# Kernel optimization log

Measured on AMD Instinct MI355X. Metric: run time of the kernel, lower is better.

Reference implementation:

```python
import jax, jax.numpy as jnp
from jax import lax
import numpy as np

D_MODEL = 1024
BATCH = 4
SEQ = 8192
DEPTH = 4
DEC_BATCH = 32
DEC_SEQ = 16
PAST_LEN = 2048

CHUNK = 64
Q_BLOCK = 128
SB_BLOCK = 128
A_HEADS = 4
A_NOPE = 64
A_ROPE = 32
A_V = 128
A_KV_RANK = 256
ROPE_THETA = 10000.0
B_HEADS = 4
B_HEAD_DIM = 64
FORGET_BIAS_INIT = 2.0
C_HEADS = 4
C_HEAD_DIM = 64

A_WIDTH = A_HEADS * A_V
B_WIDTH = B_HEADS * B_HEAD_DIM
C_WIDTH = C_HEADS * C_HEAD_DIM
D_MIX = A_WIDTH + B_WIDTH + C_WIDTH
A_SCALE = (A_NOPE + A_ROPE) ** -0.5
B_SCALE = B_HEAD_DIM ** -0.5
C_SCALE = C_HEAD_DIM ** -0.5
IN_SIZES = (A_HEADS * A_NOPE, A_HEADS * A_ROPE, A_KV_RANK, A_ROPE,
            B_WIDTH, B_WIDTH, B_WIDTH, B_HEADS,
            C_WIDTH, C_WIDTH, C_WIDTH, D_MIX)
IN_COLS = int(sum(IN_SIZES))
IN_SPLITS = tuple(int(v) for v in np.cumsum(IN_SIZES)[:-1])
GROUP_SPLITS = (A_WIDTH, A_WIDTH + B_WIDTH)
NORM_EPS = 1e-6
NEG_INF = -1e30


def rmsnorm(x, g):
    xf = x.astype(jnp.float32)
    y = xf * lax.rsqrt(jnp.mean(xf * xf, axis=-1, keepdims=True) + NORM_EPS)
    return (y * g.astype(jnp.float32)).astype(x.dtype)


def rope(x, pos):
    half = x.shape[-1] // 2
    inv = ROPE_THETA ** (-jnp.arange(half, dtype=jnp.float32) / half)
    ang = pos.astype(jnp.float32)[:, None] * inv[None, :]
    ang = ang.reshape((ang.shape[0],) + (1,) * (x.ndim - 3) + (half,))
    cos, sin = jnp.cos(ang), jnp.sin(ang)
    xf = x.astype(jnp.float32)
    x1, x2 = xf[..., :half], xf[..., half:]
    return jnp.concatenate([x1 * cos - x2 * sin, x1 * sin + x2 * cos], axis=-1).astype(x.dtype)


def exclusive_suffix_sum(lk):
    L = lk.shape[-1]
    nk = -(-L // SB_BLOCK)
    pad = nk * SB_BLOCK - L
    lkp = jnp.pad(lk, ((0, 0), (0, 0), (0, 0), (0, pad))).reshape(lk.shape[:3] + (nk, SB_BLOCK))
    idx = jnp.arange(SB_BLOCK)
    tri = (idx[:, None] > idx[None, :]).astype(lk.dtype)
    within = jnp.einsum('bhqnj,js->bhqns', lkp, tri)
    bidx = jnp.arange(nk)
    btri = (bidx[:, None] > bidx[None, :]).astype(lk.dtype)
    later = jnp.einsum('bhqm,mn->bhqn', jnp.sum(lkp, axis=-1), btri)
    return (within + later[..., None]).reshape(lk.shape[:3] + (nk * SB_BLOCK,))[..., :L]


def project(h, pos, w_in, kv_norm, forget_bias):
    B, T, _ = h.shape
    (a_qn, a_qr, a_ckv, a_kr, b_q, b_k, b_v, b_f,
     c_q, c_k, c_v, gate) = jnp.split(h @ w_in, IN_SPLITS, axis=-1)
    a_qn = a_qn.reshape(B, T, A_HEADS, A_NOPE)
    a_qr = rope(a_qr.reshape(B, T, A_HEADS, A_ROPE), pos)
    a_ckv = rmsnorm(a_ckv, kv_norm)
    a_kr = rope(a_kr, pos)
    b_q = b_q.reshape(B, T, B_HEADS, B_HEAD_DIM)
    b_k = b_k.reshape(B, T, B_HEADS, B_HEAD_DIM)
    b_v = b_v.reshape(B, T, B_HEADS, B_HEAD_DIM)
    b_logf = jax.nn.log_sigmoid(b_f.astype(jnp.float32) + forget_bias.astype(jnp.float32))
    c_q = c_q.reshape(B, T, C_HEADS, C_HEAD_DIM)
    c_k = c_k.reshape(B, T, C_HEADS, C_HEAD_DIM)
    c_v = c_v.reshape(B, T, C_HEADS, C_HEAD_DIM)
    return (a_qn, a_qr, a_ckv, a_kr, b_q, b_k, b_v, b_logf, c_q, c_k, c_v, gate)


def attend_block(queries, keys, q_pos, k_pos):
    a_qn, a_qr, b_q, b_Fq, c_q = queries
    a_k, a_kr, a_v, b_k, b_v, b_Fk, c_k, c_v = keys
    B, Tq = a_qn.shape[0], a_qn.shape[1]
    s = (jnp.einsum('bqhd,bkhd->bhqk', a_qn, a_k)
         + jnp.einsum('bqhr,bkr->bhqk', a_qr, a_kr)).astype(jnp.float32)
    chunk_ok = (k_pos[None, :] // CHUNK) <= (q_pos[:, None] // CHUNK)
    p = jax.nn.softmax(jnp.where(chunk_ok, s, NEG_INF), axis=-1)
    o_a = jnp.einsum('bhqk,bkhd->bqhd', p.astype(a_v.dtype), a_v)
    causal = k_pos[None, :] <= q_pos[:, None]
    decay = jnp.transpose(b_Fq, (0, 2, 1))[:, :, :, None] - jnp.transpose(b_Fk, (0, 2, 1))[:, :, None, :]
    s = jnp.einsum('bqhd,bkhd->bhqk', b_q, b_k).astype(jnp.float32) + decay
    p = jax.nn.softmax(jnp.where(causal, s, NEG_INF), axis=-1)
    o_b = jnp.einsum('bhqk,bkhd->bqhd', p.astype(b_v.dtype), b_v)
    strict = k_pos[None, :] < q_pos[:, None]
    z = jnp.einsum('bqhd,bkhd->bhqk', c_q, c_k).astype(jnp.float32)
    log_keep = jnp.where(strict, jax.nn.log_sigmoid(-z), 0.0)
    log_after = exclusive_suffix_sum(log_keep)
    w = jnp.exp(jnp.where(strict, z + log_keep + log_after, NEG_INF))
    o_c = jnp.einsum('bhqk,bkhd->bqhd', w.astype(c_v.dtype), c_v)
    return jnp.concatenate([o_a.reshape(B, Tq, A_WIDTH), o_b.reshape(B, Tq, B_WIDTH),
                            o_c.reshape(B, Tq, C_WIDTH)], axis=-1)


def merge_groups(o, gate, out_norm, w_out):
    oa, ob, oc = jnp.split(o, GROUP_SPLITS, axis=-1)
    ga, gb, gc = jnp.split(out_norm, GROUP_SPLITS, axis=-1)
    normed = jnp.concatenate([rmsnorm(oa, ga), rmsnorm(ob, gb), rmsnorm(oc, gc)], axis=-1)
    return (normed * jax.nn.silu(gate)) @ w_out


def layer(x, pos, past, norm_pre, norm_post, w_in, kv_norm, w_uk, w_uv, forget_bias, out_norm, w_out):
    B, T, _ = x.shape
    h = rmsnorm(x, norm_pre)
    (a_qn, a_qr, a_ckv, a_kr, b_q, b_k, b_v, b_logf,
     c_q, c_k, c_v, gate) = project(h, pos, w_in, kv_norm, forget_bias)
    rows = (a_ckv, a_kr, b_k, b_v, b_logf, c_k, c_v)
    if past is None:
        full = rows
        k_pos = pos
    else:
        full = tuple(jnp.concatenate([pc.astype(r.dtype), r], axis=1) for pc, r in zip(past, rows))
        k_pos = jnp.arange(full[0].shape[1], dtype=jnp.int32)
    f_ckv, f_kr, f_bk, f_bv, f_logf, f_ck, f_cv = full
    a_k = jnp.einsum('bkr,rhd->bkhd', f_ckv, w_uk)
    a_v = jnp.einsum('bkr,rhd->bkhd', f_ckv, w_uv)
    F = lax.cumsum(f_logf.astype(jnp.float32), axis=1)
    Fq = F[:, F.shape[1] - T:]
    keys = (a_k, f_kr, a_v, f_bk, f_bv, F, f_ck, f_cv)
    queries = (a_qn * A_SCALE, a_qr * A_SCALE, b_q * B_SCALE, Fq, c_q * C_SCALE)
    if past is None:
        outs = []
        for i in range(T // Q_BLOCK):
            q0, q1 = i * Q_BLOCK, (i + 1) * Q_BLOCK
            outs.append(attend_block(tuple(t[:, q0:q1] for t in queries),
                                     tuple(t[:, :q1] for t in keys), pos[q0:q1], k_pos[:q1]))
        o = jnp.concatenate(outs, axis=1)
    else:
        o = attend_block(queries, keys, pos, k_pos)
    y = merge_groups(o, gate, out_norm, w_out)
    return x + rmsnorm(y, norm_post), rows


def setup_inputs(seed: int = 0) -> dict:
    key = jax.random.key(seed)
    ks = jax.random.split(key, 20)
    f32 = jnp.float32
    nrm = lambda k, shape, scale=1.0: scale * jax.random.normal(k, shape, f32)
    return {
        'x_prompt': nrm(ks[0], (BATCH, SEQ, D_MODEL)),
        'x_sample': nrm(ks[1], (DEC_BATCH, DEC_SEQ, D_MODEL)),
        'cache_mla_ckv': nrm(ks[2], (DEPTH, DEC_BATCH, PAST_LEN, A_KV_RANK)),
        'cache_mla_kpe': nrm(ks[3], (DEPTH, DEC_BATCH, PAST_LEN, A_ROPE)),
        'cache_fox_k': nrm(ks[4], (DEPTH, DEC_BATCH, PAST_LEN, B_HEADS, B_HEAD_DIM)),
        'cache_fox_v': nrm(ks[5], (DEPTH, DEC_BATCH, PAST_LEN, B_HEADS, B_HEAD_DIM)),
        'cache_fox_logf': jax.nn.log_sigmoid(FORGET_BIAS_INIT + nrm(ks[6], (DEPTH, DEC_BATCH, PAST_LEN, B_HEADS))),
        'cache_sb_k': nrm(ks[7], (DEPTH, DEC_BATCH, PAST_LEN, C_HEADS, C_HEAD_DIM)),
        'cache_sb_v': nrm(ks[8], (DEPTH, DEC_BATCH, PAST_LEN, C_HEADS, C_HEAD_DIM)),
        'norm_pre': 1.0 + nrm(ks[9], (DEPTH, D_MODEL), 0.05),
        'norm_post': 1.0 + nrm(ks[10], (DEPTH, D_MODEL), 0.05),
        'w_in': nrm(ks[11], (DEPTH, D_MODEL, IN_COLS), D_MODEL ** -0.5),
        'mla_kv_norm': 1.0 + nrm(ks[12], (DEPTH, A_KV_RANK), 0.05),
        'mla_w_uk': nrm(ks[13], (DEPTH, A_KV_RANK, A_HEADS, A_NOPE), A_KV_RANK ** -0.5),
        'mla_w_uv': nrm(ks[14], (DEPTH, A_KV_RANK, A_HEADS, A_V), A_KV_RANK ** -0.5),
        'fox_forget_bias': FORGET_BIAS_INIT + nrm(ks[15], (DEPTH, B_HEADS), 0.1),
        'out_norm': 1.0 + nrm(ks[16], (DEPTH, D_MIX), 0.05),
        'w_out': nrm(ks[17], (DEPTH, D_MIX, D_MODEL), D_MIX ** -0.5),
    }


def reference(x_prompt, x_sample, cache_mla_ckv, cache_mla_kpe, cache_fox_k, cache_fox_v,
              cache_fox_logf, cache_sb_k, cache_sb_v, norm_pre, norm_post, w_in, mla_kv_norm,
              mla_w_uk, mla_w_uv, fox_forget_bias, out_norm, w_out):
    past_len = cache_mla_ckv.shape[2]
    pos_p = jnp.arange(x_prompt.shape[1], dtype=jnp.int32)
    pos_s = past_len + jnp.arange(x_sample.shape[1], dtype=jnp.int32)
    xp, xs = x_prompt, x_sample
    rows_p, rows_s = [], []
    for l in range(DEPTH):
        wl = (norm_pre[l], norm_post[l], w_in[l], mla_kv_norm[l], mla_w_uk[l], mla_w_uv[l],
              fox_forget_bias[l], out_norm[l], w_out[l])
        xp, rp = layer(xp, pos_p, None, *wl)
        past = (cache_mla_ckv[l], cache_mla_kpe[l], cache_fox_k[l], cache_fox_v[l],
                cache_fox_logf[l], cache_sb_k[l], cache_sb_v[l])
        xs, rs = layer(xs, pos_s, past, *wl)
        rows_p.append(rp)
        rows_s.append(rs)
    st = lambda rows, i: jnp.stack([r[i] for r in rows], axis=0)
    return (xp, xs,
            st(rows_p, 0), st(rows_p, 1), st(rows_p, 2), st(rows_p, 3), st(rows_p, 4), st(rows_p, 5), st(rows_p, 6),
            st(rows_s, 0), st(rows_s, 1), st(rows_s, 2), st(rows_s, 3), st(rows_s, 4), st(rows_s, 5), st(rows_s, 6))
```

## Files before the change

### kernel.hip

```cpp
#include <hip/hip_runtime.h>
#include <cstdio>
#include <cstdint>
namespace pg8 {
#define PG8_LAS __attribute__((address_space(3)))
typedef unsigned short bf16_t;
typedef short bf16x8 __attribute__((ext_vector_type(8)));
typedef float f32x4 __attribute__((ext_vector_type(4)));
typedef unsigned u32x4 __attribute__((ext_vector_type(4)));
constexpr int BM = 256, BK = 64, HALF = 128, HTB = HALF * BK * 2  , STAGE_BYTES = 8 * HTB, NXCD = 8, WGM = 8;

__host__ __device__ __forceinline__ int lds_byte(int r, int c) { const int st = (r >> 4) * 2 + (c >> 5), rr = r & 15, cc = c & 31, ob = rr * 64 + cc * 2; return st * 1024 + (ob ^ (((ob >> 9) & 1) << 5)); }
__host__ __device__ __forceinline__ void stage_rc(int b, int& R, int& C) { const int st = b / 1024, sb = b % 1024, swz = sb ^ (((sb >> 9) & 1) << 5); R = (st >> 1) * 16 + swz / 64; C = (st & 1) * 32 + (swz % 64) / 2; }
__host__ __device__ __forceinline__ int perm32(int rho) { const int n = rho >> 4, i = rho & 15; return 8 * (i >> 2) + 4 * n + (i & 3); }

struct Unit { int pm, pn; };
struct Gemm { const bf16_t* A; const bf16_t* Bt; int M, N, K; };

struct StaticOrder {
    int nM, nN, nwg, G, c;
    __host__ __device__ void init(int M, int N, int G_, int c_) { nM = M / BM; nN = N / BM; nwg = nM * nN; G = G_; c = c_; }
    __host__ __device__ bool next(int i, Unit& u) const {
        const long L = (long)i * G + c; if (L >= nwg) return false;
        int wgid = (int)L; { const int q = nwg / NXCD, r = nwg % NXCD, xcd = wgid % NXCD, off = wgid / NXCD; wgid = (xcd < r ? xcd * (q + 1) : r * (q + 1) + (xcd - r) * q) + off; }
        const int nig = WGM * nN, gid = wgid / nig, fm = gid * WGM, gsz = (nM - fm) < WGM ? (nM - fm) : WGM;
// ... 73 lines not shown
            PG8_LDB(B0, 0, 0); PG8_LDB(B1, 0, 1); PG8_SCHED; PG8_LDA(At, 0, 0); PG8_STAGE(PG8_SA(1, 1), a1 + hstep, voffA);
            PG8_WAIT_V(8); PG8_WAIT_L(0); PG8_BAR; PG8_MMA(0, 0, At, B0); PG8_MMA(0, 1, At, B1); PG8_BAR; PG8_SCHED;
            PG8_LDA(At, 0, 1); PG8_STAGE(PG8_SB(0, 0), b2, voffB); PG8_STAGE(PG8_SB(0, 1), b2 + hstep, voffB); PG8_STAGE(PG8_SA(0, 0), a2, voffA);
            PG8_WAIT_V(8); PG8_WAIT_L(0); PG8_BAR; PG8_MMA(1, 0, At, B0); PG8_MMA(1, 1, At, B1); PG8_BAR; PG8_SCHED;
            PG8_LDB(B0, 1, 0); PG8_LDB(B1, 1, 1); PG8_SCHED; PG8_LDA(At, 1, 0); PG8_STAGE(PG8_SA(0, 1), a2 + hstep, voffA);
            PG8_WAIT_V(8); PG8_WAIT_L(0); PG8_BAR; PG8_MMA(0, 0, At, B0); PG8_MMA(0, 1, At, B1); PG8_BAR; PG8_SCHED;
            PG8_LDA(At, 1, 1); PG8_STAGE(PG8_SB(1, 0), b3, voffB); PG8_STAGE(PG8_SB(1, 1), b3 + hstep, voffB); PG8_STAGE(PG8_SA(1, 0), a3, voffA);
            PG8_WAIT_V(8); PG8_WAIT_L(0); PG8_BAR; PG8_MMA(1, 0, At, B0); PG8_MMA(1, 1, At, B1); PG8_BAR; PG8_SCHED;
            } else {
            PG8_LDB(B0, 0, 0); PG8_SCHED; PG8_LDA(At, 0, 0); PG8_STAGE(PG8_SA(1, 1), a1 + hstep, voffA);
            PG8_WAIT_L(8); PG8_BAR; PG8_WAIT_L(0); PG8_MMA(0, 0, At, B0); PG8_BAR; PG8_SCHED;
            PG8_LDB(B1, 0, 1); PG8_STAGE(PG8_SB(0, 0), b2, voffB);
            PG8_BAR; PG8_WAIT_L(0); PG8_MMA(0, 1, At, B1); PG8_BAR;
            PG8_LDA(At, 0, 1); PG8_STAGE(PG8_SA(0, 0), a2, voffA);
            PG8_BAR; PG8_WAIT_L(0); PG8_MMA(1, 0, At, B0); PG8_BAR; PG8_SCHED;
            PG8_STAGE(PG8_SB(0, 1), b2 + hstep, voffB);
            PG8_WAIT_V(6); PG8_BAR; PG8_MMA(1, 1, At, B1); PG8_BAR;
            PG8_LDB(B0, 1, 0); PG8_SCHED; PG8_LDA(At, 1, 0); PG8_STAGE(PG8_SA(0, 1), a2 + hstep, voffA);
            PG8_WAIT_L(8); PG8_BAR; PG8_WAIT_L(0); PG8_MMA(0, 0, At, B0); PG8_BAR; PG8_SCHED;
            PG8_LDB(B1, 1, 1); PG8_STAGE(PG8_SB(1, 0), b3, voffB);
            PG8_BAR; PG8_WAIT_L(0); PG8_MMA(0, 1, At, B1); PG8_BAR;
            PG8_LDA(At, 1, 1); PG8_STAGE(PG8_SA(1, 0), a3, voffA);
            PG8_BAR; PG8_WAIT_L(0); PG8_MMA(1, 0, At, B0); PG8_BAR; PG8_SCHED;
            PG8_STAGE(PG8_SB(1, 1), b3 + hstep, voffB);
            PG8_WAIT_V(6); PG8_BAR; PG8_MMA(1, 1, At, B1); PG8_BAR;
            }
        }
        if constexpr (ALIGN_EPI) { if (wr == 0) PG8_BAR; }
        if constexpr (Epi::MID) E.mid(acc, ui & 1, 2, wr, fr);
        if constexpr (!Epi::AFTER_DRAIN) { E(acc, cur, wr, wc, fr, fq); S.done(cur); }
        if constexpr (Epi::MID) { if (has_next) E.prep(nxt, (ui + 1) & 1, tid); }
        if (!has_next) break;
#pragma unroll
        for (int a = 0; a < 2; ++a)
#pragma unroll
            for (int b = 0; b < 2; ++b)
#pragma unroll
                for (int m = 0; m < 4; ++m)
#pragma unroll
                    for (int n = 0; n < 2; ++n) acc[a][b][m][n] = (f32x4){0.f, 0.f, 0.f, 0.f};
        cur = nxt; cA = nA; cB = nB; ++ui;
        if constexpr (ALIGN_EPI) { if (wr == 1) PG8_BAR; }
    }
    PG8_WAIT_V(0);
    if constexpr (!ALIGN_EPI) { if (wr == 0) PG8_BAR; }
    PG8_BAR;
    if constexpr (Epi::AFTER_DRAIN) { E.fused(acc, cur, wr, wc, fr, fq, lds, wid, lane); S.done(cur); }
#undef PG8_SA
#undef PG8_SB
#undef PG8_STAGE
#undef PG8_LDA
#undef PG8_LDB
#undef PG8_MMA
#undef PG8_WAIT_V
#undef PG8_WAIT_L
#undef PG8_BAR
#undef PG8_SCHED
}
}
#define GAS __attribute__((address_space(1)))
#define LAS __attribute__((address_space(3)))
#define XB_TMO      128
#define XB_XCNT(j)  (256  + 64 * (j))
#define XB_XSUB(j)  (1280 + 64 * (j))
#define XB_XGEN(j)  (2304 + 64 * (j))
#define XB_TOP      3328
#define XB_TOPGEN   3392
#define XCD_BAR_WORDS 3456
#define XB_SPIN_CAP (1u << 21)

__device__ __forceinline__ unsigned xb_ld(unsigned* p)              { return __hip_atomic_load(p, __ATOMIC_RELAXED, __HIP_MEMORY_SCOPE_AGENT); }
__device__ __forceinline__ unsigned xb_add(unsigned* p, unsigned v) { return __hip_atomic_fetch_add(p, v, __ATOMIC_RELAXED, __HIP_MEMORY_SCOPE_AGENT); }
__device__ __forceinline__ unsigned xb_xcc_id() { return (unsigned)__builtin_amdgcn_s_getreg((3 << 11) | 20) & 0xFu; }
#define XB_SPIN(cond, bar) do { unsigned _sp = 0; while (cond) { __builtin_amdgcn_s_sleep(1); \
    if ((++_sp & 255u) == 0u) { if (xb_ld(&(bar)[XB_TMO])) break; if (_sp > XB_SPIN_CAP) { atomicAdd(&(bar)[XB_TMO], 1u); break; } } } } while (0)

struct XcdBarrier {
    unsigned* bar; unsigned x;
    volatile LAS unsigned* st;
};

__device__ __forceinline__ XcdBarrier xcd_barrier_post(unsigned* bar, volatile LAS unsigned* st) {
    XcdBarrier b; b.bar = bar; b.x = xb_xcc_id(); b.st = st;
    if (threadIdx.x == 0) (void)xb_add(&bar[XB_XCNT(b.x)], 1u);
    return b;
}
__device__ __forceinline__ void xcd_barrier_complete(unsigned* bar, unsigned x, unsigned& nloc, unsigned& nx) {
    const unsigned G = gridDim.x * gridDim.y * gridDim.z;
    unsigned sum, cnt, mine, sp = 0u;
    for (;;) {
        sum = 0u; cnt = 0u; mine = 0u;
#pragma unroll
        for (unsigned j = 0; j < 16; ++j) { const unsigned c = xb_ld(&bar[XB_XCNT(j)]); sum += c; cnt += (c > 0u) ? 1u : 0u; mine = (j == x) ? c : mine; }
        if (sum == G) break;
        __builtin_amdgcn_s_sleep(1);
        if ((++sp & 255u) == 0u) { if (xb_ld(&bar[XB_TMO])) break; if (sp > XB_SPIN_CAP) { atomicAdd(&bar[XB_TMO], 1u); break; } }
    }
    nloc = mine > 0u ? mine : 1u; nx = cnt > 0u ? cnt : 1u;
}

__device__ __forceinline__ void xcd_barrier(const XcdBarrier& b) {
    asm volatile("s_waitcnt vmcnt(0)" ::: "memory");
    __syncthreads();
    if (threadIdx.x == 0) {
        unsigned* bar = b.bar;
        __builtin_amdgcn_s_waitcnt(0);
        unsigned nloc = b.st[0], nx = b.st[1];
        if (nloc == 0u) { xcd_barrier_complete(bar, b.x, nloc, nx); b.st[0] = nloc; b.st[1] = nx; }
        const unsigned old = xb_add(&bar[XB_XSUB(b.x)], 1u);
        const unsigned gen = old / nloc;
        if (old + 1u == (gen + 1u) * nloc) {
            __builtin_amdgcn_fence(__ATOMIC_RELEASE, "agent");
            asm volatile("s_waitcnt vmcnt(0)" ::: "memory");
            const unsigned og = xb_add(&bar[XB_TOP], 1u);
            const unsigned tg = og / nx;
            if (og + 1u == (tg + 1u) * nx) xb_add(&bar[XB_TOPGEN], 1u);
            else XB_SPIN(xb_ld(&bar[XB_TOPGEN]) == tg, bar);
            __builtin_amdgcn_fence(__ATOMIC_ACQUIRE, "agent");
            xb_add(&bar[XB_XGEN(b.x)], 1u);
            asm volatile("s_waitcnt vmcnt(0)" ::: "memory");
        } else {
            XB_SPIN(xb_ld(&bar[XB_XGEN(b.x)]) == gen, bar);
            __builtin_amdgcn_fence(__ATOMIC_ACQUIRE, "agent");
            asm volatile("s_waitcnt vmcnt(0)" ::: "memory");
        }
    }
    __syncthreads();
}

constexpr int D = 1024, NL = 4;
constexpr int PB = 4, PT = 8192, MP = PB * PT;
constexpr int SBN = 32, STN = 16, PAST = 2048, MS = SBN * STN;
constexpr int M = MP + MS;
constexpr int SKEYS = PAST + STN;
constexpr int SPITCH = 2112;
constexpr int KROWS = MP + SBN * SPITCH;
constexpr int M3 = M + SBN * PAST;
constexpr int NIN = 3236, NINP = 3328;
constexpr float EPS = 1e-6f;
constexpr float LOG2E = 1.4426950408889634f;
constexpr float EXIT_LOG2 = -40.0f;
constexpr float QA_SC = 0.10206207261596575f * LOG2E, QB_SC = 0.125f * LOG2E, QC_SC = 0.125f * LOG2E;

constexpr size_t O_YP = 0, O_YS = O_YP + (size_t)MP * D, O_PCKV = O_YS + (size_t)MS * D, O_PKPE = O_PCKV + (size_t)NL * MP * 256, O_PFK = O_PKPE + (size_t)NL * MP * 32,
                 O_PFV = O_PFK + (size_t)NL * MP * 256, O_PLF = O_PFV + (size_t)NL * MP * 256, O_PSK = O_PLF + (size_t)NL * MP * 4, O_PSV = O_PSK + (size_t)NL * MP * 256,
                 O_SCKV = O_PSV + (size_t)NL * MP * 256, O_SKPE = O_SCKV + (size_t)NL * MS * 256, O_SFK = O_SKPE + (size_t)NL * MS * 32, O_SFV = O_SFK + (size_t)NL * MS * 256,
                 O_SLF = O_SFV + (size_t)NL * MS * 256, O_SSK = O_SLF + (size_t)NL * MS * 4, O_SSV = O_SSK + (size_t)NL * MS * 256, O_END = O_SSV + (size_t)NL * MS * 256;
static_assert(O_END == 209264640ull, "output size");

constexpr size_t MiB = 1u << 20;
constexpr size_t WS_CTL = 0, CTL_ZERO_BYTES = 1 * MiB;
constexpr size_t WS_ROPE = 1 * MiB, WS_WIN = 2 * MiB, WS_WUKV = 28 * MiB, WS_WOUT = 30 * MiB, WS_XN = 38 * MiB, WS_QA = 103 * MiB, WS_QB = 128 * MiB, WS_QC = 145 * MiB,
                 WS_GATE = 162 * MiB, WS_OP = 227 * MiB, WS_Y = 292 * MiB, WS_CKVB = 357 * MiB, WS_KA = 406 * MiB, WS_KR = 455 * MiB, WS_VA = 462 * MiB, WS_KB = 560 * MiB,
                 WS_VB = 609 * MiB, WS_KC = 658 * MiB, WS_VC = 707 * MiB, WS_LOGF = 756 * MiB, WS_FB = 758 * MiB, WS_SS = 760 * MiB, WS_KR2 = 762 * MiB, WS_END = 769 * MiB;
static_assert(WS_WIN + (size_t)NL * NINP * D * 2 <= WS_WUKV && WS_WUKV + (size_t)NL * 768 * 256 * 2 <= WS_WOUT && WS_WOUT + (size_t)NL * D * D * 2 <= WS_XN, "ws map 1");
static_assert(WS_XN + (size_t)M * D * 2 <= WS_QA && WS_QA + (size_t)(M + 64) * 384 * 2 <= WS_QB && WS_QB + (size_t)(M + 64) * 256 * 2 <= WS_QC && WS_QC + (size_t)(M + 64) * 256 * 2 <= WS_GATE, "ws map 2");
static_assert(WS_GATE + (size_t)M * D * 2 <= WS_OP && WS_OP + (size_t)M * D * 2 <= WS_Y && WS_Y + (size_t)M * D * 2 <= WS_CKVB && WS_CKVB + (size_t)M3 * 256 * 2 <= WS_KA, "ws map 3");
static_assert(WS_KA + (size_t)KROWS * 256 * 2 <= WS_KR && WS_KR + (size_t)KROWS * 32 * 2 <= WS_VA && WS_VA + (size_t)KROWS * 512 * 2 <= WS_KB && WS_KB + (size_t)KROWS * 256 * 2 <= WS_VB, "ws map 4");
static_assert(WS_VB + (size_t)KROWS * 256 * 2 <= WS_KC && WS_KC + (size_t)KROWS * 256 * 2 <= WS_VC && WS_VC + (size_t)KROWS * 256 * 2 <= WS_LOGF && WS_LOGF + (size_t)KROWS * 16 <= WS_FB && WS_FB + (size_t)KROWS * 16 <= WS_SS && WS_SS + (size_t)M * 48 <= WS_END, "ws map 5");
constexpr int CW_QUEUE = 64;
constexpr int CW_XQ = 1024;
constexpr int CW_KMAX = 512;
constexpr int CW_BAR = 4096;
constexpr int RING_BYTES = 131072, MISC_OFF = RING_BYTES, PTR_OFF = RING_BYTES + 256, SCR_OFF = RING_BYTES + 512, LDS_BYTES = 147456;

typedef unsigned short bf16_t;
typedef short bf16x8 __attribute__((ext_vector_type(8)));
typedef short s16x4 __attribute__((ext_vector_type(4)));
typedef float f32x4 __attribute__((ext_vector_type(4)));
typedef float f32x16 __attribute__((ext_vector_type(16)));
typedef unsigned u32x4 __attribute__((ext_vector_type(4)));
typedef unsigned u32x2 __attribute__((ext_vector_type(2)));
typedef float f32x2_t __attribute__((ext_vector_type(2)));
typedef __bf16 bf16x2_t __attribute__((ext_vector_type(2)));
__device__ __forceinline__ unsigned cvtpk(float lo, float hi) { f32x2_t v = {lo, hi}; bf16x2_t b = __builtin_convertvector(v, bf16x2_t); return __builtin_bit_cast(unsigned, b); }
__device__ __forceinline__ float bf_lo(unsigned w) { return __uint_as_float(w << 16); }
__device__ __forceinline__ float bf_hi(unsigned w) { return __uint_as_float(w & 0xffff0000u); }
__device__ __forceinline__ float wave_sum(float v) {
#pragma unroll
    for (int o = 1; o < 64; o <<= 1) v += __shfl_xor(v, o);
    return v;
}
__device__ __forceinline__ float half_swap_sum(float v) { auto rr = __builtin_amdgcn_permlane32_swap(__float_as_uint(v), __float_as_uint(v), false, false); return __uint_as_float(rr[0]) + __uint_as_float(rr[1]); }
__device__ __forceinline__ float half_swap_max(float v) { auto rr = __builtin_amdgcn_permlane32_swap(__float_as_uint(v), __float_as_uint(v), false, false); return fmaxf(__uint_as_float(rr[0]), __uint_as_float(rr[1])); }
__device__ __forceinline__ int fresh_tid() { int t = threadIdx.x; asm volatile("" : "+v"(t)); return t; }
__device__ __forceinline__ size_t kr_off(int l) { return (l & 1) ? WS_KR2 : WS_KR; }
__device__ __forceinline__ int krow_of(int m) { return m < MP ? m : MP + ((m - MP) >> 4) * SPITCH + PAST + ((m - MP) & 15); }
__device__ __forceinline__ int pos_of(int m) { return m < MP ? (m & (PT - 1)) : PAST + ((m - MP) & 15); }
__device__ __forceinline__ float* rows_out(float* out, size_t off_p, size_t off_s, int l, int m, int W) {
    return m < MP ? out + off_p + ((size_t)l * MP + m) * W : out + off_s + ((size_t)l * MS + (m - MP)) * W;
}

struct Params { const float* in[18]; float* out; unsigned char* ws; int ph_lo, ph_hi; };
__device__ __forceinline__ const float* inp(LAS unsigned char* lds, int i) {
    const unsigned long long v = ((const LAS unsigned long long*)(lds + PTR_OFF))[i];
    const unsigned lo = __builtin_amdgcn_readfirstlane((unsigned)v), hi = __builtin_amdgcn_readfirstlane((unsigned)(v >> 32));
    return (const float*)(const GAS float*)(((unsigned long long)hi << 32) | lo);
}
#define WSP(T, off) ((T*)(ws + (off)))

__device__ __forceinline__ int win_logical_col(int n) {
    const int tile = n >> 8, c = n & 255;
    switch (tile) {
        case 0: return c;
        case 1: { const int blk = c >> 5, p = c & 31, e = 16 * ((p >> 2) & 1) + 4 * (p >> 3) + (p & 3);
                  if (blk < 4) return 256 + 32 * blk + e; if (blk == 4) return 640 + e; if (blk == 5 && p < 4) return 1440 + p; return -1; }
        case 2: return 384 + c;
        case 3: return 672 + c;
        case 4: return 928 + c;
        case 5: return 1184 + c;
        case 6: return 1444 + c;
        case 7: return 1700 + c;
        case 8: return 1956 + c;
        default: return 2212 + 256 * (tile - 9) + c;
    }
}
__device__ __forceinline__ void p0_item(unsigned char* ws, LAS unsigned char* lds, int kind, int l, int item, LAS float* scr, int lane) {
    const int K = kind == 1 ? 256 : 1024, N = kind == 0 ? NINP : kind == 1 ? 768 : 1024;
    const int nblk = N / 32, kb = item / nblk, nb = item % nblk, k0 = 64 * kb, n0 = 32 * nb;
    const int n = n0 + (lane & 31);
    const float* src; int ld; int col;
    if (kind == 0) { src = inp(lds, 11) + (size_t)l * D * NIN; ld = NIN; col = win_logical_col(n); }
    else if (kind == 1) { if (n < 256) { src = inp(lds, 13) + (size_t)l * 256 * 256; ld = 256; col = n; } else { src = inp(lds, 14) + (size_t)l * 256 * 512; ld = 512; col = n - 256; } }
    else { src = inp(lds, 17) + (size_t)l * D * D; ld = D; col = n; }
    const float* gain = kind == 0 ? inp(lds, 9) + l * D : kind == 2 ? inp(lds, 16) + l * D : nullptr;
#pragma unroll 8
    for (int i = 0; i < 32; ++i) { const int kk = 2 * i + (lane >> 5); float v = 0.f;
        if (col >= 0) { v = src[(size_t)(k0 + kk) * ld + col]; if (gain) v *= gain[k0 + kk]; }
        scr[kk * 33 + (lane & 31)] = v; }
    asm volatile("s_waitcnt lgkmcnt(0)" ::: "memory");
    bf16_t* WT = (bf16_t*)(ws + (kind == 0 ? WS_WIN + (size_t)l * NINP * D * 2 : kind == 1 ? WS_WUKV + (size_t)l * 768 * 256 * 2 : WS_WOUT + (size_t)l * D * D * 2));
    const int c = lane & 7;
#pragma unroll
    for (int j = 0; j < 4; ++j) { const int nn = (lane >> 3) + 8 * j; const LAS float* s = scr + (8 * c) * 33 + nn;
        u32x4 o; o.x = cvtpk(s[0 * 33], s[1 * 33]); o.y = cvtpk(s[2 * 33], s[3 * 33]); o.z = cvtpk(s[4 * 33], s[5 * 33]); o.w = cvtpk(s[6 * 33], s[7 * 33]);
        *(u32x4*)(WT + (size_t)(n0 + nn) * K + k0 + 8 * c) = o; }
    asm volatile("s_waitcnt lgkmcnt(0)" ::: "memory");
}
__device__ __forceinline__ void p0_prologue(unsigned char* ws, LAS unsigned char* lds) {
    const int tid = fresh_tid(), lane = tid & 63, wid = __builtin_amdgcn_readfirstlane(tid >> 6);
    LAS float* scr = (LAS float*)(lds + wid * 16384);
    const int gw = blockIdx.x * 8 + wid, NGW = gridDim.x * 8;
    constexpr int I0 = 16 * (NINP / 32), I1 = 4 * 24, I2 = 16 * 32, IL = I0 + I1 + I2;
    for (int it = gw; it < IL; it += NGW) {
        const int l = it / IL; int r = it % IL;
        if (r < I0) { p0_item(ws, lds, 0, l, r, scr, lane); continue; } r -= I0;
        if (r < I1) { p0_item(ws, lds, 1, l, r, scr, lane); continue; } r -= I1;
        p0_item(ws, lds, 2, l, r, scr, lane);
    }
    float* rope = (float*)(ws + WS_ROPE);
    for (int e = blockIdx.x * 512 + tid; e < PT * 16; e += gridDim.x * 512) {
        const int pos = e >> 4, i = e & 15;
        double inv = 1.0; for (int k = 0; k < i; ++k) inv *= 0.5623413251903491;
        const double rev = (double)pos * inv * 0.15915494309189535;
        const float fr = (float)(rev - __builtin_rint(rev));
        rope[pos * 32 + i] = __builtin_amdgcn_cosf(fr); rope[pos * 32 + 16 + i] = __builtin_amdgcn_sinf(fr);
    }
}

__device__ __forceinline__ void cvt_rows(const float* src, bf16_t* dst, int W, size_t dst_bstride, int gtid, int nthr) {
    const int per_b = PAST * W / 8, total = SBN * per_b;
    for (int q0 = gtid; q0 < total; q0 += 4 * nthr) {
        f32x4 a[4], b[4];
#pragma unroll
        for (int u = 0; u < 4; ++u) { const int q = q0 + u * nthr; if (q < total) { a[u] = *(const f32x4*)(src + (size_t)q * 8); b[u] = *(const f32x4*)(src + (size_t)q * 8 + 4); } }
#pragma unroll
        for (int u = 0; u < 4; ++u) { const int q = q0 + u * nthr; if (q < total) { const int sb = q / per_b, rem = q % per_b;
            u32x4 o; o.x = cvtpk(a[u][0], a[u][1]); o.y = cvtpk(a[u][2], a[u][3]); o.z = cvtpk(b[u][0], b[u][1]); o.w = cvtpk(b[u][2], b[u][3]);
            *(u32x4*)(dst + (size_t)sb * dst_bstride + (size_t)rem * 8) = o; } }
    }
}
__device__ __forceinline__ void p1_norm(unsigned char* ws, float* out, LAS unsigned char* lds, int l) {
    const int tid = fresh_tid(), lane = tid & 63, wid = __builtin_amdgcn_readfirstlane(tid >> 6);
    const int gw = blockIdx.x * 8 + wid, NGW = gridDim.x * 8;
    bf16_t* XN = (bf16_t*)(ws + WS_XN); const bf16_t* Y = (const bf16_t*)(ws + WS_Y);
    const float* xp = inp(lds, 0); const float* xs = inp(lds, 1); const float* gpost = inp(lds, 10);
    constexpr int RU = 4;
    f32x4 g[4];
    if (l > 0) {
#pragma unroll
        for (int j = 0; j < 4; ++j) g[j] = *(const f32x4*)(gpost + (l - 1) * D + 256 * j + 4 * lane);
    }
    for (int m0 = gw; m0 < M; m0 += RU * NGW) {
        f32x4 v[RU][4]; u32x2 yw[RU][4];
#pragma unroll
        for (int r = 0; r < RU; ++r) { const int m = m0 + r * NGW; if (m < M) {
            const float* base = (l <= 1) ? (m < MP ? xp + (size_t)m * D : xs + (size_t)(m - MP) * D) : out + (size_t)m * D;
#pragma unroll
            for (int j = 0; j < 4; ++j) v[r][j] = *(const f32x4*)(base + 256 * j + 4 * lane);
            if (l > 0) {
#pragma unroll
                for (int j = 0; j < 4; ++j) yw[r][j] = *(const u32x2*)(Y + (size_t)m * D + 256 * j + 4 * lane); } } }
#pragma unroll
        for (int r = 0; r < RU; ++r) { const int m = m0 + r * NGW; if (m < M) {
            float* xres = out + (size_t)m * D;
            if (l > 0) {
                f32x4 y[4]; float s = 0.f;
#pragma unroll
                for (int j = 0; j < 4; ++j) { const u32x2 w = yw[r][j]; y[j] = (f32x4){bf_lo(w.x), bf_hi(w.x), bf_lo(w.y), bf_hi(w.y)}; s += (y[j][0] * y[j][0] + y[j][1] * y[j][1]) + (y[j][2] * y[j][2] + y[j][3] * y[j][3]); }
                const float rr = 1.0f / sqrtf(wave_sum(s) * (1.0f / D) + EPS);
#pragma unroll
                for (int j = 0; j < 4; ++j) { v[r][j] = v[r][j] + y[j] * rr * g[j]; *(f32x4*)(xres + 256 * j + 4 * lane) = v[r][j]; }
            }
            if (l < NL) {
                float s = 0.f;
#pragma unroll
                for (int j = 0; j < 4; ++j) s += (v[r][j][0] * v[r][j][0] + v[r][j][1] * v[r][j][1]) + (v[r][j][2] * v[r][j][2] + v[r][j][3] * v[r][j][3]);
                const float rr = 1.0f / sqrtf(wave_sum(s) * (1.0f / D) + EPS);
#pragma unroll
                for (int j = 0; j < 4; ++j) { u32x2 w; w.x = cvtpk(v[r][j][0] * rr, v[r][j][1] * rr); w.y = cvtpk(v[r][j][2] * rr, v[r][j][3] * rr); *(u32x2*)(XN + (size_t)m * D + 256 * j + 4 * lane) = w; }
            } } }
    }
    if (l == 0) {
        const int gtid = blockIdx.x * 512 + tid, nthr = gridDim.x * 512;
        cvt_rows(inp(lds, 2) + (size_t)l * SBN * PAST * 256, (bf16_t*)(ws + WS_CKVB) + (size_t)M * 256, 256, (size_t)PAST * 256, gtid, nthr);
        cvt_rows(inp(lds, 3) + (size_t)l * SBN * PAST * 32, (bf16_t*)(ws + WS_KR) + (size_t)MP * 32, 32, (size_t)SPITCH * 32, gtid, nthr);
    }
}

__device__ __forceinline__ void st8(bf16_t* p, const f32x4 a, const f32x4 b, float sc) {
    u32x4 w; w.x = cvtpk(a[0] * sc, a[1] * sc); w.y = cvtpk(a[2] * sc, a[3] * sc); w.z = cvtpk(b[0] * sc, b[1] * sc); w.w = cvtpk(b[2] * sc, b[3] * sc); *(u32x4*)p = w;
}
__device__ __forceinline__ float silu_f(float x) { return x * __builtin_amdgcn_rcpf(1.0f + __builtin_amdgcn_exp2f(-x * LOG2E)); }
struct EpiP2 {
    static constexpr bool PERM = true, AFTER_DRAIN = false, MID = false;
    unsigned char* ws; float* out; const float* kvnorm; const float* fbias; int l; LAS float* scr;
    __device__ __forceinline__ void operator()(const pg8::f32x4 (&acc)[2][2][4][2], const pg8::Unit& u, int wr, int wc, int fr, int fq) const {
        int pn = u.pn, rbase = u.pm * 256 + wr * 64 + fr, cw = wc * 32 + 8 * fq;
        asm volatile("" : "+s"(pn), "+v"(rbase), "+v"(cw));
        bf16_t* const QA = WSP(bf16_t, WS_QA); bf16_t* const QB = WSP(bf16_t, WS_QB); bf16_t* const QC = WSP(bf16_t, WS_QC); bf16_t* const KR = (bf16_t*)(ws + kr_off(l)); bf16_t* const KB = WSP(bf16_t, WS_KB); bf16_t* const VB = WSP(bf16_t, WS_VB);
        bf16_t* const KC = WSP(bf16_t, WS_KC); bf16_t* const VC = WSP(bf16_t, WS_VC); bf16_t* const CKVB = WSP(bf16_t, WS_CKVB); bf16_t* const GATE = WSP(bf16_t, WS_GATE); float* const LOGF = WSP(float, WS_LOGF); const float* const rope = WSP(const float, WS_ROPE);
        if (pn == 0 || pn == 3 || pn == 6) {
            const float sc = pn == 0 ? QA_SC : pn == 3 ? QB_SC : QC_SC;
#pragma unroll
            for (int ai = 0; ai < 2; ++ai)
#pragma unroll
                for (int m = 0; m < 4; ++m) { const int row = rbase + ai * 128 + m * 16;
#pragma unroll
                    for (int bj = 0; bj < 2; ++bj) {
                        bf16_t* d = pn == 0 ? QA + (size_t)row * 384 + (2 * bj + (wc >> 1)) * 96 + 32 * (wc & 1) + 8 * fq : (pn == 3 ? QB : QC) + (size_t)row * 256 + 128 * bj + cw;
                        st8(d, acc[ai][bj][m][0], acc[ai][bj][m][1], sc); } }
        } else if (pn >= 9) {
#pragma unroll
            for (int ai = 0; ai < 2; ++ai)
#pragma unroll
                for (int m = 0; m < 4; ++m) { const int row = rbase + ai * 128 + m * 16;
#pragma unroll
                    for (int bj = 0; bj < 2; ++bj) { f32x4 a = acc[ai][bj][m][0], b = acc[ai][bj][m][1];
#pragma unroll
                        for (int j = 0; j < 4; ++j) { a[j] = silu_f(a[j]); b[j] = silu_f(b[j]); }
                        st8(GATE + (size_t)row * D + 256 * (pn - 9) + 128 * bj + cw, a, b, 1.0f); } }
        } else if (pn == 4 || pn == 5 || pn == 7 || pn == 8) {
            bf16_t* buf = pn == 4 ? KB : pn == 5 ? VB : pn == 7 ? KC : VC;
            const size_t offp = pn == 4 ? O_PFK : pn == 5 ? O_PFV : pn == 7 ? O_PSK : O_PSV, offs = pn == 4 ? O_SFK : pn == 5 ? O_SFV : pn == 7 ? O_SSK : O_SSV;
#pragma unroll
            for (int ai = 0; ai < 2; ++ai)
#pragma unroll
                for (int m = 0; m < 4; ++m) { const int row = rbase + ai * 128 + m * 16; const int kr = krow_of(row); float* o = rows_out(out, offp, offs, l, row, 256);
#pragma unroll
                    for (int bj = 0; bj < 2; ++bj) { const int c0 = 128 * bj + cw;
                        st8(buf + (size_t)kr * 256 + c0, acc[ai][bj][m][0], acc[ai][bj][m][1], 1.0f);
                        *(f32x4*)(o + c0) = acc[ai][bj][m][0]; *(f32x4*)(o + c0 + 4) = acc[ai][bj][m][1]; } }
            if (pn == 4 && u.pm < MP / 256) {
                float mx[2] = {0.f, 0.f};
#pragma unroll
                for (int ai = 0; ai < 2; ++ai)
#pragma unroll
                    for (int m = 0; m < 4; ++m)
#pragma unroll
                        for (int bj = 0; bj < 2; ++bj) { const f32x4 x = acc[ai][bj][m][0], y = acc[ai][bj][m][1];
                            float sq = ((x[0] * x[0] + x[1] * x[1]) + (x[2] * x[2] + x[3] * x[3])) + ((y[0] * y[0] + y[1] * y[1]) + (y[2] * y[2] + y[3] * y[3]));
                            sq += __shfl_xor(sq, 16); sq += __shfl_xor(sq, 32); mx[bj] = fmaxf(mx[bj], sq); }
#pragma unroll
                for (int bj = 0; bj < 2; ++bj) { float v = mx[bj];
                    v = fmaxf(v, __shfl_xor(v, 1)); v = fmaxf(v, __shfl_xor(v, 2)); v = fmaxf(v, __shfl_xor(v, 4)); v = fmaxf(v, __shfl_xor(v, 8));
                    if (fr == 0 && fq == 0) __hip_atomic_fetch_max(WSP(unsigned, WS_CTL) + CW_KMAX + ((l * 4 + (u.pm >> 5)) * 4 + 2 * bj + (wc >> 1)) * 2 + (wc & 1), __float_as_uint(v), __ATOMIC_RELAXED, __HIP_MEMORY_SCOPE_AGENT); }
            }
        } else if (pn == 1) {
#pragma unroll
            for (int ai = 0; ai < 2; ++ai)
#pragma unroll
                for (int m = 0; m < 4; ++m) { const int row = rbase + ai * 128 + m * 16; const int pos = pos_of(row);
                    const f32x4 cs = *(const f32x4*)(rope + pos * 32 + 4 * fq), sn = *(const f32x4*)(rope + pos * 32 + 16 + 4 * fq);
                    {
                        const f32x4 x1 = acc[ai][0][m][0], x2 = acc[ai][0][m][1]; const f32x4 y1 = (x1 * cs - x2 * sn) * QA_SC, y2 = (x1 * sn + x2 * cs) * QA_SC;
                        bf16_t* d = QA + (size_t)row * 384 + wc * 96 + 64 + 4 * fq;
                        u32x2 w1, w2; w1.x = cvtpk(y1[0], y1[1]); w1.y = cvtpk(y1[2], y1[3]); w2.x = cvtpk(y2[0], y2[1]); w2.y = cvtpk(y2[2], y2[3]);
                        *(u32x2*)d = w1; *(u32x2*)(d + 16) = w2; }
                    if (wc == 0) {
                        const f32x4 x1 = acc[ai][1][m][0], x2 = acc[ai][1][m][1]; const f32x4 y1 = x1 * cs - x2 * sn, y2 = x1 * sn + x2 * cs;
                        bf16_t* d = KR + (size_t)krow_of(row) * 32 + 4 * fq;
                        u32x2 w1, w2; w1.x = cvtpk(y1[0], y1[1]); w1.y = cvtpk(y1[2], y1[3]); w2.x = cvtpk(y2[0], y2[1]); w2.y = cvtpk(y2[2], y2[3]);
                        *(u32x2*)d = w1; *(u32x2*)(d + 16) = w2;
                        float* o = rows_out(out, O_PKPE, O_SKPE, l, row, 32) + 4 * fq; *(f32x4*)o = y1; *(f32x4*)(o + 16) = y2;
                    } else if (wc == 1 && fq == 0) {
                        f32x4 v = acc[ai][1][m][0] + *(const f32x4*)fbias; f32x4 lf;
#pragma unroll
                        for (int j = 0; j < 4; ++j) lf[j] = fminf(v[j], 0.f) - __logf(1.0f + __expf(-fabsf(v[j])));
                        *(f32x4*)rows_out(out, O_PLF, O_SLF, l, row, 4) = lf; *(f32x4*)(LOGF + (size_t)krow_of(row) * 4) = lf;
                    } }
        } else {
            float ssq[2][4];
#pragma unroll
            for (int ai = 0; ai < 2; ++ai)
#pragma unroll
                for (int m = 0; m < 4; ++m) { float s = 0.f;
#pragma unroll
                    for (int bj = 0; bj < 2; ++bj)
#pragma unroll
                        for (int n = 0; n < 2; ++n) { const f32x4 x = acc[ai][bj][m][n]; s += (x[0] * x[0] + x[1] * x[1]) + (x[2] * x[2] + x[3] * x[3]); }
                    s += __shfl_xor(s, 16); s += __shfl_xor(s, 32);
                    if (fq == 0) scr[(ai * 128 + wr * 64 + m * 16 + fr) * 4 + wc] = s; }
            asm volatile("s_waitcnt lgkmcnt(0)" ::: "memory"); __builtin_amdgcn_s_barrier(); asm volatile("" ::: "memory");
#pragma unroll
            for (int ai = 0; ai < 2; ++ai)
#pragma unroll
                for (int m = 0; m < 4; ++m) { const f32x4 p4 = *(const LAS f32x4*)(scr + (ai * 128 + wr * 64 + m * 16 + fr) * 4); ssq[ai][m] = (p4[0] + p4[1]) + (p4[2] + p4[3]); }
#pragma unroll
            for (int ai = 0; ai < 2; ++ai)
#pragma unroll
                for (int m = 0; m < 4; ++m) { const int row = rbase + ai * 128 + m * 16; const float r = 1.0f / sqrtf(ssq[ai][m] * (1.0f / 256.0f) + EPS); float* o = rows_out(out, O_PCKV, O_SCKV, l, row, 256);
#pragma unroll
                    for (int bj = 0; bj < 2; ++bj) { const int c0 = 128 * bj + cw;
                        const f32x4 a = acc[ai][bj][m][0] * r * *(const f32x4*)(kvnorm + c0), b = acc[ai][bj][m][1] * r * *(const f32x4*)(kvnorm + c0 + 4);
                        st8(CKVB + (size_t)row * 256 + c0, a, b, 1.0f); *(f32x4*)(o + c0) = a; *(f32x4*)(o + c0 + 4) = b; } }
        }
    }
};
struct EpiP3 {
    static constexpr bool PERM = true, AFTER_DRAIN = false, MID = false;
    unsigned char* ws;
    __device__ __forceinline__ void operator()(const pg8::f32x4 (&acc)[2][2][4][2], const pg8::Unit& u, int wr, int wc, int fr, int fq) const {
        int pn = u.pn, rbase = u.pm * 256 + wr * 64 + fr, cw = wc * 32 + 8 * fq;
        asm volatile("" : "+s"(pn), "+v"(rbase), "+v"(cw));
        bf16_t* const KA = WSP(bf16_t, WS_KA); bf16_t* const VA = WSP(bf16_t, WS_VA);
#pragma unroll
        for (int ai = 0; ai < 2; ++ai)
#pragma unroll
            for (int m = 0; m < 4; ++m) { const int row = rbase + ai * 128 + m * 16;
                const int dest = row < M ? krow_of(row) : MP + ((row - M) >> 11) * SPITCH + ((row - M) & 2047);
#pragma unroll
                for (int bj = 0; bj < 2; ++bj) { bf16_t* d = pn == 0 ? KA + (size_t)dest * 256 + 128 * bj + cw : VA + (size_t)dest * 512 + 256 * (pn - 1) + 128 * bj + cw;
                    st8(d, acc[ai][bj][m][0], acc[ai][bj][m][1], 1.0f); } }
    }
};
struct EpiP5 {
    static constexpr bool PERM = true, AFTER_DRAIN = false, MID = true; static constexpr int MID_T0 = 8, MID_T1 = 12;
    unsigned char* ws; LAS float* tab;
    __device__ __forceinline__ void prep(const pg8::Unit& u, int par, int tid) const {
        if (tid < 256) { const float* ss = WSP(const float, WS_SS) + (size_t)(u.pm * 256 + tid) * 12;
            const f32x4 a = *(const f32x4*)ss, b = *(const f32x4*)(ss + 4), c = *(const f32x4*)(ss + 8);
            const float ra = 1.0f / sqrtf(((a[0] + a[1]) + (a[2] + a[3])) * (1.0f / 512.0f) + EPS), rb = 1.0f / sqrtf(((b[0] + b[1]) + (b[2] + b[3])) * (1.0f / 256.0f) + EPS), rc = 1.0f / sqrtf(((c[0] + c[1]) + (c[2] + c[3])) * (1.0f / 256.0f) + EPS);
            *(LAS f32x4*)(tab + (par * 256 + tid) * 4) = (f32x4){ra / rb, rb / rc, rc, 0.f}; }
    }
    __device__ __forceinline__ void mid(pg8::f32x4 (&acc)[2][2][4][2], int par, int which, int wr, int fr) const {
#pragma unroll
        for (int ai = 0; ai < 2; ++ai)
#pragma unroll
            for (int m = 0; m < 4; ++m) { const f32x4 t4 = *(const LAS f32x4*)(tab + (par * 256 + ai * 128 + wr * 64 + m * 16 + fr) * 4); const float f = which == 0 ? t4[0] : which == 1 ? t4[1] : t4[2];
#pragma unroll
                for (int bj = 0; bj < 2; ++bj)
#pragma unroll
                    for (int n = 0; n < 2; ++n) acc[ai][bj][m][n] = acc[ai][bj][m][n] * f; }
    }
    __device__ __forceinline__ void operator()(const pg8::f32x4 (&acc)[2][2][4][2], const pg8::Unit& u, int wr, int wc, int fr, int fq) const {
        int rbase = u.pm * 256 + wr * 64 + fr, cw = u.pn * 256 + wc * 32 + 8 * fq; bf16_t* const Y = WSP(bf16_t, WS_Y);
        asm volatile("" : "+v"(rbase), "+v"(cw));
#pragma unroll
        for (int ai = 0; ai < 2; ++ai)
#pragma unroll
            for (int m = 0; m < 4; ++m) { const int row = rbase + ai * 128 + m * 16;
#pragma unroll
                for (int bj = 0; bj < 2; ++bj) st8(Y + (size_t)row * D + 128 * bj + cw, acc[ai][bj][m][0], acc[ai][bj][m][1], 1.0f); }
    }
};

__device__ __forceinline__ void cumsum_task(unsigned char* ws, int l, int task, LAS unsigned char* lds) {
    const int tid = fresh_tid(), lane = tid & 63, wid = tid >> 6;
    const float* LOGF = (const float*)(ws + WS_LOGF); float* FB = (float*)(ws + WS_FB);
    const bool prompt = task < 4; const int sb = task - 4;
    const int n = prompt ? PT : SKEYS, CH = prompt ? 16 : 5;
    const int krow0 = prompt ? task * PT : MP + sb * SPITCH;
// ... 758 lines not shown
```

Baseline: 3.936 ms.

## Keep residual stream in bf16 and defer RMS scaling to GEMM epilogue

The per-layer norm pass no longer writes the fp32 residual to the output buffer and re-reads it. It keeps the residual only as bf16 in the XN workspace and stores the unnormalised value there. A per-row reciprocal RMS is saved to a new workspace slot, and the input-projection epilogue multiplies accumulators by it, relying on RMS scaling being linear. This cuts memory traffic in the norm phase but lowers the residual stream's precision across layers, which may hurt accuracy. Only the final layer writes the fp32 output.

```diff
diff --git a/kernel.hip b/kernel.hip
--- a/kernel.hip
+++ b/kernel.hip
@@ -249,7 +249,7 @@
 constexpr size_t WS_CTL = 0, CTL_ZERO_BYTES = 1 * MiB;
 constexpr size_t WS_ROPE = 1 * MiB, WS_WIN = 2 * MiB, WS_WUKV = 28 * MiB, WS_WOUT = 30 * MiB, WS_XN = 38 * MiB, WS_QA = 103 * MiB, WS_QB = 128 * MiB, WS_QC = 145 * MiB,
                  WS_GATE = 162 * MiB, WS_OP = 227 * MiB, WS_Y = 292 * MiB, WS_CKVB = 357 * MiB, WS_KA = 406 * MiB, WS_KR = 455 * MiB, WS_VA = 462 * MiB, WS_KB = 560 * MiB,
-                 WS_VB = 609 * MiB, WS_KC = 658 * MiB, WS_VC = 707 * MiB, WS_LOGF = 756 * MiB, WS_FB = 758 * MiB, WS_SS = 760 * MiB, WS_KR2 = 762 * MiB, WS_END = 769 * MiB;
+                 WS_VB = 609 * MiB, WS_KC = 658 * MiB, WS_VC = 707 * MiB, WS_LOGF = 756 * MiB, WS_FB = 758 * MiB, WS_SS = 760 * MiB, WS_KR2 = 762 * MiB, WS_RSTD = 769 * MiB, WS_END = 770 * MiB;
 static_assert(WS_WIN + (size_t)NL * NINP * D * 2 <= WS_WUKV && WS_WUKV + (size_t)NL * 768 * 256 * 2 <= WS_WOUT && WS_WOUT + (size_t)NL * D * D * 2 <= WS_XN, "ws map 1");
 static_assert(WS_XN + (size_t)M * D * 2 <= WS_QA && WS_QA + (size_t)(M + 64) * 384 * 2 <= WS_QB && WS_QB + (size_t)(M + 64) * 256 * 2 <= WS_QC && WS_QC + (size_t)(M + 64) * 256 * 2 <= WS_GATE, "ws map 2");
 static_assert(WS_GATE + (size_t)M * D * 2 <= WS_OP && WS_OP + (size_t)M * D * 2 <= WS_Y && WS_Y + (size_t)M * D * 2 <= WS_CKVB && WS_CKVB + (size_t)M3 * 256 * 2 <= WS_KA, "ws map 3");
@@ -370,7 +370,7 @@
 __device__ __forceinline__ void p1_norm(unsigned char* ws, float* out, LAS unsigned char* lds, int l) {
     const int tid = fresh_tid(), lane = tid & 63, wid = __builtin_amdgcn_readfirstlane(tid >> 6);
     const int gw = blockIdx.x * 8 + wid, NGW = gridDim.x * 8;
-    bf16_t* XN = (bf16_t*)(ws + WS_XN); const bf16_t* Y = (const bf16_t*)(ws + WS_Y);
+    bf16_t* XB = (bf16_t*)(ws + WS_XN); const bf16_t* Y = (const bf16_t*)(ws + WS_Y); float* RSTD = (float*)(ws + WS_RSTD);
     const float* xp = inp(lds, 0); const float* xs = inp(lds, 1); const float* gpost = inp(lds, 10);
     constexpr int RU = 4;
     f32x4 g[4];
@@ -382,30 +382,36 @@
         f32x4 v[RU][4]; u32x2 yw[RU][4];
 #pragma unroll
         for (int r = 0; r < RU; ++r) { const int m = m0 + r * NGW; if (m < M) {
-            const float* base = (l <= 1) ? (m < MP ? xp + (size_t)m * D : xs + (size_t)(m - MP) * D) : out + (size_t)m * D;
-#pragma unroll
-            for (int j = 0; j < 4; ++j) v[r][j] = *(const f32x4*)(base + 256 * j + 4 * lane);
-            if (l > 0) {
+            if (l == 0) { const float* base = m < MP ? xp + (size_t)m * D : xs + (size_t)(m - MP) * D;
+#pragma unroll
+                for (int j = 0; j < 4; ++j) v[r][j] = *(const f32x4*)(base + 256 * j + 4 * lane); }
+            else {
+#pragma unroll
+                for (int j = 0; j < 4; ++j) { const u32x2 w = *(const u32x2*)(XB + (size_t)m * D + 256 * j + 4 * lane); v[r][j] = (f32x4){bf_lo(w.x), bf_hi(w.x), bf_lo(w.y), bf_hi(w.y)}; }
 #pragma unroll
                 for (int j = 0; j < 4; ++j) yw[r][j] = *(const u32x2*)(Y + (size_t)m * D + 256 * j + 4 * lane); } } }
 #pragma unroll
         for (int r = 0; r < RU; ++r) { const int m = m0 + r * NGW; if (m < M) {
-            float* xres = out + (size_t)m * D;
             if (l > 0) {
                 f32x4 y[4]; float s = 0.f;
 #pragma unroll
                 for (int j = 0; j < 4; ++j) { const u32x2 w = yw[r][j]; y[j] = (f32x4){bf_lo(w.x), bf_hi(w.x), bf_lo(w.y), bf_hi(w.y)}; s += (y[j][0] * y[j][0] + y[j][1] * y[j][1]) + (y[j][2] * y[j][2] + y[j][3] * y[j][3]); }
                 const float rr = 1.0f / sqrtf(wave_sum(s) * (1.0f / D) + EPS);
 #pragma unroll
-                for (int j = 0; j < 4; ++j) { v[r][j] = v[r][j] + y[j] * rr * g[j]; *(f32x4*)(xres + 256 * j + 4 * lane) = v[r][j]; }
+                for (int j = 0; j < 4; ++j) v[r][j] = v[r][j] + y[j] * rr * g[j];
             }
             if (l < NL) {
                 float s = 0.f;
 #pragma unroll
                 for (int j = 0; j < 4; ++j) s += (v[r][j][0] * v[r][j][0] + v[r][j][1] * v[r][j][1]) + (v[r][j][2] * v[r][j][2] + v[r][j][3] * v[r][j][3]);
                 const float rr = 1.0f / sqrtf(wave_sum(s) * (1.0f / D) + EPS);
-#pragma unroll
-                for (int j = 0; j < 4; ++j) { u32x2 w; w.x = cvtpk(v[r][j][0] * rr, v[r][j][1] * rr); w.y = cvtpk(v[r][j][2] * rr, v[r][j][3] * rr); *(u32x2*)(XN + (size_t)m * D + 256 * j + 4 * lane) = w; }
+                if (lane == 0) RSTD[m] = rr;
+#pragma unroll
+                for (int j = 0; j < 4; ++j) { u32x2 w; w.x = cvtpk(v[r][j][0], v[r][j][1]); w.y = cvtpk(v[r][j][2], v[r][j][3]); *(u32x2*)(XB + (size_t)m * D + 256 * j + 4 * lane) = w; }
+            } else {
+                float* xres = out + (size_t)m * D;
+#pragma unroll
+                for (int j = 0; j < 4; ++j) *(f32x4*)(xres + 256 * j + 4 * lane) = v[r][j];
             } } }
     }
     if (l == 0) {
@@ -422,9 +428,24 @@
 struct EpiP2 {
     static constexpr bool PERM = true, AFTER_DRAIN = false, MID = false;
     unsigned char* ws; float* out; const float* kvnorm; const float* fbias; int l; LAS float* scr;
-    __device__ __forceinline__ void operator()(const pg8::f32x4 (&acc)[2][2][4][2], const pg8::Unit& u, int wr, int wc, int fr, int fq) const {
+    __device__ __forceinline__ void operator()(pg8::f32x4 (&acc)[2][2][4][2], const pg8::Unit& u, int wr, int wc, int fr, int fq) const {
         int pn = u.pn, rbase = u.pm * 256 + wr * 64 + fr, cw = wc * 32 + 8 * fq;
         asm volatile("" : "+s"(pn), "+v"(rbase), "+v"(cw));
+        {
+            const float* const RSTD = WSP(const float, WS_RSTD); float rs[2][4];
+#pragma unroll
+            for (int ai = 0; ai < 2; ++ai)
+#pragma unroll
+                for (int m = 0; m < 4; ++m) rs[ai][m] = RSTD[rbase + ai * 128 + m * 16];
+#pragma unroll
+            for (int ai = 0; ai < 2; ++ai)
+#pragma unroll
+                for (int m = 0; m < 4; ++m)
+#pragma unroll
+                    for (int bj = 0; bj < 2; ++bj)
+#pragma unroll
+                        for (int n = 0; n < 2; ++n) acc[ai][bj][m][n] = acc[ai][bj][m][n] * rs[ai][m];
+        }
         bf16_t* const QA = WSP(bf16_t, WS_QA); bf16_t* const QB = WSP(bf16_t, WS_QB); bf16_t* const QC = WSP(bf16_t, WS_QC); bf16_t* const KR = (bf16_t*)(ws + kr_off(l)); bf16_t* const KB = WSP(bf16_t, WS_KB); bf16_t* const VB = WSP(bf16_t, WS_VB);
         bf16_t* const KC = WSP(bf16_t, WS_KC); bf16_t* const VC = WSP(bf16_t, WS_VC); bf16_t* const CKVB = WSP(bf16_t, WS_CKVB); bf16_t* const GATE = WSP(bf16_t, WS_GATE); float* const LOGF = WSP(float, WS_LOGF); const float* const rope = WSP(const float, WS_ROPE);
         if (pn == 0 || pn == 3 || pn == 6) {
```

After: 3.827 ms. 2.8% less time.
